# Kernel optimization log

Hardware: AMD Instinct MI355X
Metric: run time of the kernel (lower is better)

## Reference

```python
"""One inference step (1 layer) of a hybrid streaming encoder with parallel head groups.

Layer (pre-RMSNorm, plain residual adds, macaron):
  x = x + 0.5 * SwiGLU_1(rmsnorm(x))
  h = rmsnorm(x); u = h @ w_in   (single combined projection, columns split among head groups)
     GLA head group (4 heads, dk=64, dv=128): per-token causal gated linear attention,
         S_t = diag(a_t) S_{t-1} + k_t^T v_t,  o_t = q_t S_t,  a_t = sigmoid(low-rank(h_t))^(1/16)
         evaluated in blocks of CHUNK positions; per-head RMSNorm; swish output gate
     short-conv group (512 channels): B * causal_depthwise_conv3(C * h_c)
  x = x + concat([gla, conv]) @ w_out
  x = x + 0.5 * SwiGLU_2(rmsnorm(x))
final rmsnorm. 16 learned meta tokens are prepended to the prompt streams and dropped from y_prompt.

Inputs:
  x_prompt   (BATCH, SEQ, D_MODEL)       first frames of new streams (positions 0..SEQ-1)
  x_sample   (DEC_BATCH, DEC_SEQ, D_MODEL) next frames of running streams (positions PAST_LEN..)
  state_gla  (DEPTH, DEC_BATCH, N_GLA_HEADS, GLA_DK, GLA_DV)  carried GLA matrix state
  cache_conv (DEPTH, DEC_BATCH, CONV_W-1, D_CONV)              last 2 conv-input rows
  weights (leading DEPTH axis), meta (N_META, D_MODEL), norm_final (D_MODEL,)
Outputs (tuple):
  y_prompt        (BATCH, SEQ, D_MODEL)
  y_sample        (DEC_BATCH, DEC_SEQ, D_MODEL)
  new_state_gla_p (DEPTH, BATCH, N_GLA_HEADS, GLA_DK, GLA_DV)
  new_conv_p      (DEPTH, BATCH, CONV_W-1, D_CONV)
  new_state_gla_s (DEPTH, DEC_BATCH, N_GLA_HEADS, GLA_DK, GLA_DV)
  new_conv_s      (DEPTH, DEC_BATCH, CONV_W-1, D_CONV)
"""
import jax, jax.numpy as jnp
from jax import lax

D_MODEL = 1024
BATCH = 32
SEQ = 2048
DEPTH = 1
DEC_BATCH = 32
DEC_SEQ = 64

CHUNK = 64
N_META = 16
D_MIX = D_MODEL
D_GLA = D_MIX // 2
N_GLA_HEADS = 4
GLA_DV = D_GLA // N_GLA_HEADS
GLA_DK = GLA_DV // 2
D_GLA_K = N_GLA_HEADS * GLA_DK
GATE_RANK = 16
GATE_TAU = 16.0
D_CONV = D_MIX - D_GLA
CONV_W = 3
D_FF = 2816
EPS = 1e-6

SPLIT_POINTS = (
    D_GLA_K,
    2 * D_GLA_K,
    2 * D_GLA_K + D_GLA,
    2 * D_GLA_K + 2 * D_GLA,
    2 * D_GLA_K + 2 * D_GLA + GATE_RANK,
    2 * D_GLA_K + 2 * D_GLA + GATE_RANK + D_CONV,
    2 * D_GLA_K + 2 * D_GLA + GATE_RANK + 2 * D_CONV,
)
D_IN = 2 * D_GLA_K + 2 * D_GLA + GATE_RANK + 3 * D_CONV


def rms_norm(x, g):
    xf = x.astype(jnp.float32)
    y = xf * lax.rsqrt(jnp.mean(xf * xf, axis=-1, keepdims=True) + EPS)
    return (y * g.astype(jnp.float32)).astype(x.dtype)


def swiglu_ffn(x, w_up, w_down):
    gate, up = jnp.split(x @ w_up, 2, axis=-1)
    return (jax.nn.silu(gate) * up) @ w_down


def gla_blocked(q, k, v, log_a, s0, block):
    '''Per-token gated linear attention recurrence evaluated block by block.
    q, k, log_a: (B, L, H, DK) float32; v: (B, L, H, DV); s0: (B, H, DK, DV); L % block == 0.
    Returns o (B, L, H, DV) and final state (B, H, DK, DV).'''
    b, l, h, _ = q.shape
    dv = v.shape[-1]
    n = l // block

    def to_blocks(t):
        return jnp.moveaxis(t.reshape(b, n, block, h, t.shape[-1]), 1, 0)

    causal = jnp.tril(jnp.ones((block, block), dtype=bool))[None, :, :, None, None]

    def step(s, inp):
        qc, kc, vc, lc = inp
        g = jnp.cumsum(lc, axis=1)
        g_last = g[:, -1]
        diff = jnp.where(causal, g[:, :, None] - g[:, None, :], -jnp.inf)
        att = jnp.einsum('bihd,bjhd,bijhd->bijh', qc, kc, jnp.exp(diff))
        o_intra = jnp.einsum('bijh,bjhv->bihv', att, vc)
        o_inter = jnp.einsum('bihk,bhkv->bihv', qc * jnp.exp(g), s)
        s_new = jnp.exp(g_last)[..., None] * s + jnp.einsum(
            'bjhk,bjhv->bhkv', kc * jnp.exp(g_last[:, None] - g), vc)
        return s_new, o_intra + o_inter

    s_fin, o = lax.scan(step, s0, (to_blocks(q), to_blocks(k), to_blocks(v), to_blocks(log_a)))
    return jnp.moveaxis(o, 0, 1).reshape(b, l, h, dv), s_fin


def token_mix(h, s_gla, conv_buf, w_in, w_a2, b_a, g_head, w_conv, w_out):
    '''h: (B, L, D_MODEL) normalised; s_gla: (B, H, DK, DV); conv_buf: (B, CONV_W-1, D_CONV).'''
    b, l, _ = h.shape
    f32 = jnp.float32
    q, k, v, r, a_lr, gate_b, gate_c, hc = jnp.split(h @ w_in, SPLIT_POINTS, axis=-1)

    log_a = jax.nn.log_sigmoid((a_lr @ w_a2 + b_a).astype(f32)) / GATE_TAU
    qh = q.astype(f32).reshape(b, l, N_GLA_HEADS, GLA_DK) * GLA_DK ** -0.5
    kh = k.astype(f32).reshape(b, l, N_GLA_HEADS, GLA_DK)
    vh = v.astype(f32).reshape(b, l, N_GLA_HEADS, GLA_DV)
    lah = log_a.reshape(b, l, N_GLA_HEADS, GLA_DK)
    pad = (-l) % CHUNK
    front = lambda t: jnp.pad(t, ((0, 0), (pad, 0), (0, 0), (0, 0)))
    o, s_new = gla_blocked(front(qh), front(kh), front(vh), front(lah), s_gla.astype(f32), CHUNK)
    o = o[:, pad:]
    o = o * lax.rsqrt(jnp.mean(o * o, axis=-1, keepdims=True) + EPS) * g_head.astype(f32)
    o_gla = (o.reshape(b, l, D_GLA) * jax.nn.silu(r.astype(f32))).astype(h.dtype)

    u = gate_c * hc
    u_ext = jnp.concatenate([conv_buf.astype(u.dtype), u], axis=1)
    conv = sum(w_conv[i] * u_ext[:, i:i + l] for i in range(CONV_W))
    o_conv = gate_b * conv
    new_buf = u_ext[:, -(CONV_W - 1):]

    y = jnp.concatenate([o_gla, o_conv], axis=-1) @ w_out
    return y, s_new, new_buf


def layer(x, s_gla, conv_buf, n1, wu1, wd1, n2, w_in, w_a2, b_a, g_head, w_conv, w_out, n3, wu2, wd2):
    x = x + 0.5 * swiglu_ffn(rms_norm(x, n1), wu1, wd1)
    y, s_new, c_new = token_mix(rms_norm(x, n2), s_gla, conv_buf, w_in, w_a2, b_a, g_head, w_conv, w_out)
    x = x + y
    x = x + 0.5 * swiglu_ffn(rms_norm(x, n3), wu2, wd2)
    return x, s_new, c_new


def setup_inputs(seed: int = 0) -> dict:
    key = jax.random.key(seed)
    ks = jax.random.split(key, 20)
    f32 = jnp.float32
    nrm = lambda kk, shape, scale: jax.random.normal(kk, shape, f32) * scale
    gain = lambda kk, shape: 1.0 + 0.01 * jax.random.normal(kk, shape, f32)
    return {
        'x_prompt': nrm(ks[0], (BATCH, SEQ, D_MODEL), 1.0),
        'x_sample': nrm(ks[1], (DEC_BATCH, DEC_SEQ, D_MODEL), 1.0),
        'state_gla': nrm(ks[2], (DEPTH, DEC_BATCH, N_GLA_HEADS, GLA_DK, GLA_DV), 1.0),
        'cache_conv': nrm(ks[3], (DEPTH, DEC_BATCH, CONV_W - 1, D_CONV), 1.0),
        'meta': nrm(ks[4], (N_META, D_MODEL), 1.0),
        'norm_ffn1': gain(ks[5], (DEPTH, D_MODEL)),
        'w_up1': nrm(ks[6], (DEPTH, D_MODEL, 2 * D_FF), D_MODEL ** -0.5),
        'w_down1': nrm(ks[7], (DEPTH, D_FF, D_MODEL), D_FF ** -0.5),
        'norm_mix': gain(ks[8], (DEPTH, D_MODEL)),
        'w_in': nrm(ks[9], (DEPTH, D_MODEL, D_IN), D_MODEL ** -0.5),
        'w_a2': nrm(ks[10], (DEPTH, GATE_RANK, D_GLA_K), GATE_RANK ** -0.5),
        'b_a': nrm(ks[11], (DEPTH, D_GLA_K), 0.1),
        'g_head': gain(ks[12], (DEPTH, GLA_DV)),
        'w_conv': nrm(ks[13], (DEPTH, CONV_W, D_CONV), CONV_W ** -0.5),
        'w_out': nrm(ks[14], (DEPTH, D_MIX, D_MODEL), D_MIX ** -0.5),
        'norm_ffn2': gain(ks[15], (DEPTH, D_MODEL)),
        'w_up2': nrm(ks[16], (DEPTH, D_MODEL, 2 * D_FF), D_MODEL ** -0.5),
        'w_down2': nrm(ks[17], (DEPTH, D_FF, D_MODEL), D_FF ** -0.5),
        'norm_final': gain(ks[18], (D_MODEL,)),
    }


def reference(x_prompt, x_sample, state_gla, cache_conv, meta, norm_ffn1, w_up1, w_down1,
              norm_mix, w_in, w_a2, b_a, g_head, w_conv, w_out, norm_ffn2, w_up2, w_down2,
              norm_final):
    bp = x_prompt.shape[0]
    meta_b = jnp.broadcast_to(meta.astype(x_prompt.dtype)[None], (bp, N_META, D_MODEL))
    xp = jnp.concatenate([meta_b, x_prompt], axis=1)
    xs = x_sample
    s0_p = jnp.zeros((bp, N_GLA_HEADS, GLA_DK, GLA_DV), jnp.float32)
    c0_p = jnp.zeros((bp, CONV_W - 1, D_CONV), x_prompt.dtype)
    sp_l, cp_l, ss_l, cs_l = [], [], [], []
    for i in range(DEPTH):
        lw = (norm_ffn1[i], w_up1[i], w_down1[i], norm_mix[i], w_in[i], w_a2[i], b_a[i],
              g_head[i], w_conv[i], w_out[i], norm_ffn2[i], w_up2[i], w_down2[i])
        xp, sp, cp = layer(xp, s0_p, c0_p, *lw)
        xs, ss, cs = layer(xs, state_gla[i], cache_conv[i], *lw)
        sp_l.append(sp.astype(state_gla.dtype))
        cp_l.append(cp.astype(cache_conv.dtype))
        ss_l.append(ss.astype(state_gla.dtype))
        cs_l.append(cs.astype(cache_conv.dtype))
    y_prompt = rms_norm(xp[:, N_META:], norm_final)
    y_sample = rms_norm(xs, norm_final)
    return (y_prompt, y_sample, jnp.stack(sp_l), jnp.stack(cp_l), jnp.stack(ss_l), jnp.stack(cs_l))
```

## Files before the change

kernel.hip:

```cpp
#include <hip/hip_runtime.h>
#include <hip/hip_cooperative_groups.h>
#include <cstdio>
#include <cstdint>
namespace cg = cooperative_groups;
namespace pg8 {
#define PG8_LAS __attribute__((address_space(3)))
typedef unsigned short bf16_t;
typedef short bf16x8 __attribute__((ext_vector_type(8)));
typedef float f32x4 __attribute__((ext_vector_type(4)));
typedef unsigned u32x4 __attribute__((ext_vector_type(4)));
constexpr int BM = 256, BK = 64, HALF = 128, HTB = HALF * BK * 2  , STAGE_BYTES = 8 * HTB, NXCD = 8, WGM = 8;

__host__ __device__ __forceinline__ int lds_byte(int r, int c) { const int st = (r >> 4) * 2 + (c >> 5), rr = r & 15, cc = c & 31, ob = rr * 64 + cc * 2; return st * 1024 + (ob ^ (((ob >> 9) & 1) << 5)); }
__host__ __device__ __forceinline__ void stage_rc(int b, int& R, int& C) { const int st = b / 1024, sb = b % 1024, swz = sb ^ (((sb >> 9) & 1) << 5); R = (st >> 1) * 16 + swz / 64; C = (st & 1) * 32 + (swz % 64) / 2; }
__host__ __device__ __forceinline__ int perm32(int rho) { const int n = rho >> 4, i = rho & 15; return 8 * (i >> 2) + 4 * n + (i & 3); }

struct Unit { int pm, pn; };
struct Gemm { const bf16_t* A; const bf16_t* Bt; int M, N, K; };

struct StaticOrder {
    int nM, nN, nwg, G, c;
    __host__ __device__ void init(int M, int N, int G_, int c_) { nM = M / BM; nN = N / BM; nwg = nM * nN; G = G_; c = c_; }
    __host__ __device__ bool next(int i, Unit& u) const {
        const long L = (long)i * G + c; if (L >= nwg) return false;
// ... 114 lines not shown
    if constexpr (!ALIGN_EPI) { if (wr == 0) PG8_BAR; }
    PG8_BAR;
    if constexpr (Epi::AFTER_DRAIN) { E.fused(acc, cur, wr, wc, fr, fq, lds, wid, lane); S.done(cur); }
#undef PG8_SA
#undef PG8_SB
#undef PG8_STAGE
#undef PG8_LDA
#undef PG8_LDB
#undef PG8_MMA
#undef PG8_WAIT_V
#undef PG8_WAIT_L
#undef PG8_BAR
#undef PG8_SCHED
}
}
using pg8::bf16_t; using pg8::f32x4; using pg8::bf16x8; using pg8::u32x4; using pg8::Unit; using pg8::cvt_pk_bf16;
#define LAS __attribute__((address_space(3)))
typedef unsigned u32x2 __attribute__((ext_vector_type(2)));
typedef float f32x2 __attribute__((ext_vector_type(2)));
constexpr int DM = 1024, NBP = 32, SEQ = 2048, NMETA = 16, LP = SEQ + NMETA, NBS = 32, DSEQ = 64;
constexpr int MP = NBP * LP, MS = NBS * DSEQ, M = MP + MS;
constexpr int FF = 2816, NUP = 2 * FF, NIN = 3328, DIN = 3088;
constexpr int NH = 4, DK = 64, DV = 128;
constexpr float EPS = 1e-6f;
static_assert(M % 256 == 0, "M");
constexpr size_t OUT_YP = 0, OUT_YS = (size_t)NBP * SEQ * DM, OUT_SP = OUT_YS + (size_t)MS * DM, OUT_CP = OUT_SP + (size_t)NBP * NH * DK * DV,
                 OUT_SS = OUT_CP + (size_t)NBP * 2 * 512, OUT_CS = OUT_SS + (size_t)NBS * NH * DK * DV, OUT_END = OUT_CS + (size_t)NBS * 2 * 512;
constexpr size_t MiB = 1u << 20;
constexpr size_t WS_SS = 0, SS_STRIDE = 512 * 1024;
constexpr size_t WS_WUP1 = 2 * MiB, WS_WDN1 = 13 * MiB, WS_WIN = 19 * MiB, WS_WOUT = 26 * MiB, WS_WUP2 = 28 * MiB, WS_WDN2 = 39 * MiB;
constexpr size_t WS_XB = 48 * MiB;
constexpr size_t WS_ACT = 184 * MiB;
constexpr size_t WS_QK = 184 * MiB, WS_U = 450 * MiB, WS_LA = 517 * MiB;
constexpr size_t WS_MIX = 584 * MiB, WS_END = 718 * MiB;
static_assert(WS_ACT + (size_t)M * FF * 2 <= WS_MIX && WS_LA + (size_t)M * 256 * 4 <= WS_MIX && WS_U + (size_t)M * 512 * 2 <= WS_LA && WS_QK + (size_t)M * 2048 * 2 <= WS_U, "ws map");
static_assert(WS_XB + (size_t)M * DM * 2 <= WS_ACT && WS_MIX + (size_t)M * DM * 2 <= WS_END && WS_WDN2 + (size_t)DM * FF * 2 <= WS_XB, "ws map");

__device__ __forceinline__ const float* xin_row(const float* xp, const float* meta, const float* xs, int R) {
    if (R < MP) { const int b = R / LP, t = R - b * LP; return t < NMETA ? meta + (size_t)t * DM : xp + ((size_t)b * SEQ + (t - NMETA)) * DM; }
    return xs + (size_t)(R - MP) * DM;
}
__device__ __forceinline__ float* yout_row(float* out, int R) {
    if (R < MP) { const int b = R / LP, t = R - b * LP; return t < NMETA ? nullptr : out + ((size_t)b * SEQ + (t - NMETA)) * DM; }
    return out + OUT_YS + (size_t)(R - MP) * DM;
}
__device__ __forceinline__ float bf_lo(unsigned w) { return __uint_as_float(w << 16); }
__device__ __forceinline__ float bf_hi(unsigned w) { return __uint_as_float(w & 0xffff0000u); }
__device__ __forceinline__ float silu_f(float g) { return g * __builtin_amdgcn_rcpf(1.f + __expf(-g)); }
__device__ __forceinline__ float wave_sum(float v) {
#pragma unroll
    for (int o = 1; o < 64; o <<= 1) v += __shfl_xor(v, o);
    return v;
}

struct EpiUp {
    static constexpr bool PERM = true, AFTER_DRAIN = false;
    bf16_t* O; const float* ss;
    __device__ __forceinline__ void operator()(const f32x4 (&acc)[2][2][4][2], const Unit& u, int wr, int wc, int fr, int fq) const {
        const int row0 = u.pm * 256 + wr * 64 + fr, col0 = u.pn * 128 + wc * 32 + 8 * fq;
#pragma unroll
        for (int ai = 0; ai < 2; ++ai)
#pragma unroll
            for (int m = 0; m < 4; ++m) {
                const int row = row0 + ai * 128 + m * 16;
                const float rs = rsqrtf(ss[row] * (1.0f / DM) + EPS);
                float o[8];
#pragma unroll
                for (int n = 0; n < 2; ++n)
#pragma unroll
                    for (int j = 0; j < 4; ++j) { const float g = acc[ai][0][m][n][j] * rs, up = acc[ai][1][m][n][j] * rs; o[4 * n + j] = silu_f(g) * up; }
                u32x4 w; w.x = cvt_pk_bf16(o[0], o[1]); w.y = cvt_pk_bf16(o[2], o[3]); w.z = cvt_pk_bf16(o[4], o[5]); w.w = cvt_pk_bf16(o[6], o[7]);
                *(u32x4*)(O + (size_t)row * FF + col0) = w;
            }
    }
};
template <int MODE> struct EpiRes {
    static constexpr bool PERM = true, AFTER_DRAIN = false;
    const float *xp, *meta, *xs; bf16_t* XB; float* out; float* ss;
    __device__ __forceinline__ void operator()(const f32x4 (&acc)[2][2][4][2], const Unit& u, int wr, int wc, int fr, int fq) const {
        const float alpha = (MODE == 1) ? 1.0f : 0.5f;
#pragma unroll
        for (int ai = 0; ai < 2; ++ai)
#pragma unroll
            for (int m = 0; m < 4; ++m) {
                const int row = u.pm * 256 + ai * 128 + wr * 64 + m * 16 + fr;
                const float* xr = nullptr; float* yr = nullptr;
                if (MODE == 0) xr = xin_row(xp, meta, xs, row);
                if (MODE == 2) yr = yout_row(out, row);
                float sq = 0.f;
#pragma unroll
                for (int bj = 0; bj < 2; ++bj) {
                    const int col = u.pn * 256 + bj * 128 + wc * 32 + 8 * fq;
                    f32x4 b0, b1;
                    if (MODE == 0) { b0 = *(const f32x4*)(xr + col); b1 = *(const f32x4*)(xr + col + 4); }
                    else { const u32x4 w = *(const u32x4*)(XB + (size_t)row * DM + col);
                        b0 = (f32x4){bf_lo(w.x), bf_hi(w.x), bf_lo(w.y), bf_hi(w.y)}; b1 = (f32x4){bf_lo(w.z), bf_hi(w.z), bf_lo(w.w), bf_hi(w.w)}; }
                    const f32x4 v0 = b0 + acc[ai][bj][m][0] * alpha, v1 = b1 + acc[ai][bj][m][1] * alpha;
                    sq += (v0[0] * v0[0] + v0[1] * v0[1]) + (v0[2] * v0[2] + v0[3] * v0[3]) + (v1[0] * v1[0] + v1[1] * v1[1]) + (v1[2] * v1[2] + v1[3] * v1[3]);
                    if (MODE < 2) { u32x4 w; w.x = cvt_pk_bf16(v0[0], v0[1]); w.y = cvt_pk_bf16(v0[2], v0[3]); w.z = cvt_pk_bf16(v1[0], v1[1]); w.w = cvt_pk_bf16(v1[2], v1[3]);
                        *(u32x4*)(XB + (size_t)row * DM + col) = w; }
                    else if (yr) { *(f32x4*)(yr + col) = v0; *(f32x4*)(yr + col + 4) = v1; }
                }
                sq += __shfl_xor(sq, 16); sq += __shfl_xor(sq, 32);
                if (fq == 0) unsafeAtomicAdd(ss + row, sq);
            }
    }
};
__device__ __forceinline__ float log_sigmoid_f(float z) { const float e = __expf(-fabsf(z)); return fminf(z, 0.f) - __logf(1.f + e); }
struct EpiWin {
    static constexpr bool PERM = true, AFTER_DRAIN = false;
    bf16_t* QK; bf16_t* U; float* LA; const float* ss; const float* b_a;
    __device__ __forceinline__ void operator()(const f32x4 (&acc)[2][2][4][2], const Unit& u, int wr, int wc, int fr, int fq) const {
        const int pn = u.pn;
#pragma unroll
        for (int ai = 0; ai < 2; ++ai)
#pragma unroll
            for (int m = 0; m < 4; ++m) {
                const int row = u.pm * 256 + ai * 128 + wr * 64 + m * 16 + fr;
                const float rs = rsqrtf(ss[row] * (1.0f / DM) + EPS);
                if (pn < 8) {
                    const float sc = (pn == 0) ? rs * 0.125f : rs;
#pragma unroll
                    for (int bj = 0; bj < 2; ++bj) { const f32x4 v0 = acc[ai][bj][m][0] * sc, v1 = acc[ai][bj][m][1] * sc;
                        u32x4 w; w.x = cvt_pk_bf16(v0[0], v0[1]); w.y = cvt_pk_bf16(v0[2], v0[3]); w.z = cvt_pk_bf16(v1[0], v1[1]); w.w = cvt_pk_bf16(v1[2], v1[3]);
                        *(u32x4*)(QK + (size_t)row * 2048 + pn * 256 + bj * 128 + wc * 32 + 8 * fq) = w; }
                } else if (pn < 12) {
                    const float r2 = rs * rs;
                    const f32x4 v0 = acc[ai][0][m][0] * acc[ai][1][m][0] * r2, v1 = acc[ai][0][m][1] * acc[ai][1][m][1] * r2;
                    u32x4 w; w.x = cvt_pk_bf16(v0[0], v0[1]); w.y = cvt_pk_bf16(v0[2], v0[3]); w.z = cvt_pk_bf16(v1[0], v1[1]); w.w = cvt_pk_bf16(v1[2], v1[3]);
                    *(u32x4*)(U + (size_t)row * 512 + (pn - 8) * 128 + wc * 32 + 8 * fq) = w;
                } else {
#pragma unroll
                    for (int bj = 0; bj < 2; ++bj)
#pragma unroll
// ... 30 lines not shown
    constexpr int NITEMS = 2 * I_UP + 2 * I_DN + I_IN + I_OUT;
    bf16_t* WUP1 = (bf16_t*)(a.ws + WS_WUP1); bf16_t* WDN1 = (bf16_t*)(a.ws + WS_WDN1); bf16_t* WIN = (bf16_t*)(a.ws + WS_WIN);
    bf16_t* WOUT = (bf16_t*)(a.ws + WS_WOUT); bf16_t* WUP2 = (bf16_t*)(a.ws + WS_WUP2); bf16_t* WDN2 = (bf16_t*)(a.ws + WS_WDN2);
    for (int it = gw; it < NITEMS; it += NGW) {
        int r = it;
        if (r < 2 * I_UP) { const bool second = r >= I_UP; if (second) r -= I_UP; const int nblk = NUP / 32, kb = r / nblk, nb = r % nblk;
            tr_item(second ? a.wu2 : a.wu1, NUP, up_src_col(32 * nb), second ? a.n3 : a.n1, second ? WUP2 : WUP1, DM, 32 * nb, 64 * kb, scr, lane); continue; }
        r -= 2 * I_UP;
        if (r < 2 * I_DN) { const bool second = r >= I_DN; if (second) r -= I_DN; const int nblk = DM / 32, kb = r / nblk, nb = r % nblk;
            tr_item(second ? a.wd2 : a.wd1, DM, 32 * nb, nullptr, second ? WDN2 : WDN1, FF, 32 * nb, 64 * kb, scr, lane); continue; }
        r -= 2 * I_DN;
        if (r < I_IN) { const int nblk = 3072 / 32, kb = r / nblk, nb = r % nblk;
            tr_item(a.win, DIN, win_src_col(32 * nb), a.n2, WIN, DM, 32 * nb, 64 * kb, scr, lane); continue; }
        r -= I_IN;
        { const int nblk = DM / 32, kb = r / nblk, nb = r % nblk; tr_item(a.wout, DM, 32 * nb, nullptr, WOUT, DM, 32 * nb, 64 * kb, scr, lane); }
    }
    for (int e = gw * 64 + lane; e < 256 * DM; e += NGW * 64) { const int n = e >> 10, k = e & 1023; const float* wr_ = a.win + (size_t)k * DIN + 1536; float s = 0.f;
#pragma unroll
        for (int r = 0; r < 16; ++r) s += wr_[r] * a.wa2[r * 256 + n];
        s *= a.n2[k]; const unsigned short b = (unsigned short)(cvt_pk_bf16(s, 0.f) & 0xffffu); WIN[(size_t)(3072 + n) * DM + k] = b; }
    bf16_t* XB = (bf16_t*)(a.ws + WS_XB); float* ss0 = (float*)(a.ws + WS_SS);
    for (int R = gw; R < M; R += NGW) {
        const f32x4* xr = (const f32x4*)xin_row(a.xp, a.meta, a.xs, R) + lane; f32x4 v[4]; float s = 0.f;
#pragma unroll
        for (int j = 0; j < 4; ++j) { v[j] = xr[64 * j]; s += (v[j][0] * v[j][0] + v[j][1] * v[j][1]) + (v[j][2] * v[j][2] + v[j][3] * v[j][3]); }
        s = wave_sum(s);
        u32x2* o8 = (u32x2*)(XB + (size_t)R * DM) + lane;
#pragma unroll
        for (int j = 0; j < 4; ++j) { u32x2 w; w.x = cvt_pk_bf16(v[j][0], v[j][1]); w.y = cvt_pk_bf16(v[j][2], v[j][3]); o8[64 * j] = w; }
        if (lane == 0) { ss0[R] = s; ss0[R + SS_STRIDE / 4] = 0.f; ss0[R + 2 * (SS_STRIDE / 4)] = 0.f; ss0[R + 3 * (SS_STRIDE / 4)] = 0.f; }
    }
}

struct GlaArgs { const bf16_t* QK; const float* LA; const bf16_t* U; bf16_t* MIX; const float* state_in; const float* cache_conv; const float* g_head; const float* w_conv; float* out; };
constexpr int RS = 144;
constexpr int VRS = 272;
constexpr int L_G = 0, L_VR = 16384, L_QT = 0, L_ATT = 9216, L_KT = 18432, L_KTT = 27648, L_G2 = 36864, L_EGL = 53248, L_SSQ = 53504, L_VT = 54016, L_ST = 72448, ST_BYTES = 128 * RS;
__device__ __forceinline__ bf16x8 ldf(LAS const unsigned char* base, int row, int ks, int fq) { return *(const LAS bf16x8*)(base + row * RS + ks * 64 + fq * 16); }
__device__ __forceinline__ void gla_unit(const GlaArgs& a, LAS unsigned char* lds, int unit, int tid, int wave, int lane) {
    const bool samp = unit >= 128; const int s = (unit & 127) >> 2, h = unit & 3;
    const int L = samp ? DSEQ : LP; const int row0 = samp ? MP + s * DSEQ : s * LP;
    const int fr = lane & 15, fq = lane >> 4, rb = wave & 3, vh = wave >> 2;
    LAS float* G = (LAS float*)(lds + L_G); LAS float* G2 = (LAS float*)(lds + L_G2); LAS float* EGL = (LAS float*)(lds + L_EGL); LAS float* SSQ = (LAS float*)(lds + L_SSQ);
    f32x4 Sacc[4], gh[4];
    const size_t sbase = (size_t)(s * NH + h) * DK * DV;
#pragma unroll
    for (int vt = 0; vt < 4; ++vt) { const int v = 64 * vh + 16 * vt + fr;
#pragma unroll
        for (int jj = 0; jj < 4; ++jj) Sacc[vt][jj] = samp ? a.state_in[sbase + (size_t)(16 * rb + 4 * fq + jj) * DV + v] : 0.f;
        u32x2 w; w.x = cvt_pk_bf16(Sacc[vt][0], Sacc[vt][1]); w.y = cvt_pk_bf16(Sacc[vt][2], Sacc[vt][3]);
        *(LAS u32x2*)(lds + L_ST + v * RS + (16 * rb + 4 * fq) * 2) = w;
        gh[vt] = *(const f32x4*)(a.g_head + 64 * vh + 16 * vt + 4 * fq); }
    const int lt = tid >> 3, ld0 = (tid & 7) * 8;
    const int vt_t = tid >> 4, vc = tid & 15;
    u32x4 pq, pk, pv0, pv1; f32x4 pl0, pl1;
    const u32x4 z4 = (u32x4){0u, 0u, 0u, 0u}; const f32x4 zf = (f32x4){0.f, 0.f, 0.f, 0.f};
#define GLA_ISSUE(T0) do { \
        const int tq_ = (T0) + lt; if (tq_ < L) { const bf16_t* p_ = a.QK + (size_t)(row0 + tq_) * 2048 + h * 64 + ld0; pq = *(const u32x4*)p_; pk = *(const u32x4*)(p_ + 256); } else { pq = z4; pk = z4; } \
        const int ta_ = (T0) + vt_t; if (ta_ < L) { pv0 = *(const u32x4*)(a.QK + (size_t)(row0 + ta_) * 2048 + 512 + h * 128 + vc * 8); pl0 = *(const f32x4*)(a.LA + (size_t)(row0 + ta_) * 256 + h * 64 + vc * 4); } else { pv0 = z4; pl0 = zf; } \
        const int tb_ = ta_ + 32; if (tb_ < L) { pv1 = *(const u32x4*)(a.QK + (size_t)(row0 + tb_) * 2048 + 512 + h * 128 + vc * 8); pl1 = *(const f32x4*)(a.LA + (size_t)(row0 + tb_) * 256 + h * 64 + vc * 4); } else { pv1 = z4; pl1 = zf; } \
    } while (0)
    GLA_ISSUE(0);
    const int nch = (L + 63) >> 6;
    for (int c = 0; c < nch; ++c) {
        const int t0 = c * 64, cur = c & 1;
        __syncthreads();
        *(LAS f32x4*)(G + vt_t * 64 + vc * 4) = pl0; *(LAS f32x4*)(G + (vt_t + 32) * 64 + vc * 4) = pl1;
        *(LAS u32x4*)(lds + L_VR + vt_t * VRS + vc * 16) = pv0; *(LAS u32x4*)(lds + L_VR + (vt_t + 32) * VRS + vc * 16) = pv1;
        __syncthreads();
        { const int d = tid & 63; float run = 0.f;
            for (int t = 0; t < 8 * wave; ++t) run += G[t * 64 + d];
#pragma unroll
            for (int e = 0; e < 8; ++e) { run += G[(8 * wave + e) * 64 + d]; G2[(8 * wave + e) * 64 + d] = run; }
            if (wave == 7) EGL[d] = __expf(run); }
        { const int v = tid & 127, tg = tid >> 7; unsigned w[8];
#pragma unroll
            for (int e = 0; e < 8; ++e) { const unsigned lo = *(const LAS unsigned short*)(lds + L_VR + (16 * tg + 2 * e) * VRS + v * 2), hi = *(const LAS unsigned short*)(lds + L_VR + (16 * tg + 2 * e + 1) * VRS + v * 2); w[e] = lo | (hi << 16); }
            *(LAS u32x4*)(lds + L_VT + v * RS + tg * 32) = (u32x4){w[0], w[1], w[2], w[3]}; *(LAS u32x4*)(lds + L_VT + v * RS + tg * 32 + 16) = (u32x4){w[4], w[5], w[6], w[7]}; }
        __syncthreads();
        { const f32x4 g0 = *(const LAS f32x4*)(G2 + lt * 64 + ld0), g1 = *(const LAS f32x4*)(G2 + lt * 64 + ld0 + 4);
            const float gq[8] = {g0[0], g0[1], g0[2], g0[3], g1[0], g1[1], g1[2], g1[3]};
            const float qv[8] = {bf_lo(pq.x), bf_hi(pq.x), bf_lo(pq.y), bf_hi(pq.y), bf_lo(pq.z), bf_hi(pq.z), bf_lo(pq.w), bf_hi(pq.w)};
            const float kv[8] = {bf_lo(pk.x), bf_hi(pk.x), bf_lo(pk.y), bf_hi(pk.y), bf_lo(pk.z), bf_hi(pk.z), bf_lo(pk.w), bf_hi(pk.w)};
            float qt[8], kt[8];
#pragma unroll
            for (int e = 0; e < 8; ++e) { qt[e] = qv[e] * __expf(gq[e]); kt[e] = kv[e] * __expf(-gq[e]); }
            *(LAS u32x4*)(lds + L_QT + lt * RS + ld0 * 2) = (u32x4){cvt_pk_bf16(qt[0], qt[1]), cvt_pk_bf16(qt[2], qt[3]), cvt_pk_bf16(qt[4], qt[5]), cvt_pk_bf16(qt[6], qt[7])};
            *(LAS u32x4*)(lds + L_KT + lt * RS + ld0 * 2) = (u32x4){cvt_pk_bf16(kt[0], kt[1]), cvt_pk_bf16(kt[2], kt[3]), cvt_pk_bf16(kt[4], kt[5]), cvt_pk_bf16(kt[6], kt[7])}; }
        if (c + 1 < nch) GLA_ISSUE(t0 + 64);
        const int orow = t0 + 16 * rb + fr; const bool ovalid = orow < L;
        u32x2 rg[4];
#pragma unroll
        for (int vt = 0; vt < 4; ++vt) rg[vt] = ovalid ? *(const u32x2*)(a.QK + (size_t)(row0 + orow) * 2048 + 1024 + h * 128 + 64 * vh + 16 * vt + 4 * fq) : (u32x2){0u, 0u};
        __syncthreads();
        { const int d = tid & 63; unsigned w[4];
#pragma unroll
            for (int e = 0; e < 4; ++e) { const unsigned lo = *(const LAS unsigned short*)(lds + L_KT + (8 * wave + 2 * e) * RS + d * 2), hi = *(const LAS unsigned short*)(lds + L_KT + (8 * wave + 2 * e + 1) * RS + d * 2); w[e] = lo | (hi << 16); }
            *(LAS u32x4*)(lds + L_KTT + d * RS + wave * 16) = (u32x4){w[0], w[1], w[2], w[3]}; }
#pragma unroll
        for (int tt = 0; tt < 2; ++tt) { const int tile = 2 * wave + tt, ib = tile >> 2, jb = tile & 3; f32x4 acc = zf;
            if (jb <= ib) {
#pragma unroll
                for (int ks = 0; ks < 2; ++ks) acc = __builtin_amdgcn_mfma_f32_16x16x32_bf16(ldf(lds + L_KT, 16 * jb + fr, ks, fq), ldf(lds + L_QT, 16 * ib + fr, ks, fq), acc, 0, 0, 0);
                if (jb == ib) {
#pragma unroll
                    for (int jj = 0; jj < 4; ++jj) if (4 * fq + jj > fr) acc[jj] = 0.f; } }
            u32x2 w; w.x = cvt_pk_bf16(acc[0], acc[1]); w.y = cvt_pk_bf16(acc[2], acc[3]);
            *(LAS u32x2*)(lds + L_ATT + (16 * ib + fr) * RS + (16 * jb + 4 * fq) * 2) = w; }
        __syncthreads();
        f32x4 o[4]; float sq = 0.f;
        { const bf16x8 ya0 = ldf(lds + L_ATT, 16 * rb + fr, 0, fq), ya1 = ldf(lds + L_ATT, 16 * rb + fr, 1, fq), ya2 = ldf(lds + L_QT, 16 * rb + fr, 0, fq), ya3 = ldf(lds + L_QT, 16 * rb + fr, 1, fq);
            const bf16x8 kx0 = ldf(lds + L_KTT, 16 * rb + fr, 0, fq), kx1 = ldf(lds + L_KTT, 16 * rb + fr, 1, fq);
            const f32x4 eg = *(const LAS f32x4*)(EGL + 16 * rb + 4 * fq);
            LAS const unsigned char* STc = lds + L_ST + cur * ST_BYTES; LAS unsigned char* STn = lds + L_ST + (cur ^ 1) * ST_BYTES;
#pragma unroll
            for (int vt = 0; vt < 4; ++vt) { const int v0 = 64 * vh + 16 * vt;
                const bf16x8 vx0 = ldf(lds + L_VT, v0 + fr, 0, fq), vx1 = ldf(lds + L_VT, v0 + fr, 1, fq), sx0 = ldf(STc, v0 + fr, 0, fq), sx1 = ldf(STc, v0 + fr, 1, fq);
                f32x4 acc = zf;
                acc = __builtin_amdgcn_mfma_f32_16x16x32_bf16(vx0, ya0, acc, 0, 0, 0); acc = __builtin_amdgcn_mfma_f32_16x16x32_bf16(vx1, ya1, acc, 0, 0, 0);
                acc = __builtin_amdgcn_mfma_f32_16x16x32_bf16(sx0, ya2, acc, 0, 0, 0); acc = __builtin_amdgcn_mfma_f32_16x16x32_bf16(sx1, ya3, acc, 0, 0, 0);
                o[vt] = acc; sq += (acc[0] * acc[0] + acc[1] * acc[1]) + (acc[2] * acc[2] + acc[3] * acc[3]);
                f32x4 sa = Sacc[vt];
                sa = __builtin_amdgcn_mfma_f32_16x16x32_bf16(kx0, vx0, sa, 0, 0, 0); sa = __builtin_amdgcn_mfma_f32_16x16x32_bf16(kx1, vx1, sa, 0, 0, 0);
                sa = sa * eg; Sacc[vt] = sa;
                u32x2 w; w.x = cvt_pk_bf16(sa[0], sa[1]); w.y = cvt_pk_bf16(sa[2], sa[3]);
                *(LAS u32x2*)(STn + (v0 + fr) * RS + (16 * rb + 4 * fq) * 2) = w; } }
        sq += __shfl_xor(sq, 16); sq += __shfl_xor(sq, 32);
        if (fq == 0) SSQ[vh * 64 + 16 * rb + fr] = sq;
        __syncthreads();
        { const float rs = rsqrtf((SSQ[16 * rb + fr] + SSQ[64 + 16 * rb + fr]) * (1.0f / DV) + EPS);
            if (ovalid) {
#pragma unroll
                for (int vt = 0; vt < 4; ++vt) { const float r0 = bf_lo(rg[vt].x), r1 = bf_hi(rg[vt].x), r2 = bf_lo(rg[vt].y), r3 = bf_hi(rg[vt].y);
                    u32x2 w; w.x = cvt_pk_bf16(o[vt][0] * rs * gh[vt][0] * silu_f(r0), o[vt][1] * rs * gh[vt][1] * silu_f(r1)); w.y = cvt_pk_bf16(o[vt][2] * rs * gh[vt][2] * silu_f(r2), o[vt][3] * rs * gh[vt][3] * silu_f(r3));
                    *(u32x2*)(a.MIX + (size_t)(row0 + orow) * DM + h * 128 + 64 * vh + 16 * vt + 4 * fq) = w; } } }
    }
#undef GLA_ISSUE
    float* sout = a.out + (samp ? OUT_SS : OUT_SP) + sbase;
#pragma unroll
    for (int vt = 0; vt < 4; ++vt)
#pragma unroll
        for (int jj = 0; jj < 4; ++jj) sout[(size_t)(16 * rb + 4 * fq + jj) * DV + 64 * vh + 16 * vt + fr] = Sacc[vt][jj];
    __syncthreads();
}
__device__ __forceinline__ void conv_pass(const GlaArgs& a, int gtid, int nthreads) {
    for (int item = gtid; item < M * 64; item += nthreads) {
        const int R = item >> 6, c8 = (item & 63) * 8;
        int b, t, L; bool samp = R >= MP;
        if (!samp) { b = R / LP; t = R - b * LP; L = LP; } else { const int r2 = R - MP; b = r2 >> 6; t = r2 & 63; L = DSEQ; }
        float u2[8], u1[8], u0[8], bb[8];
        { const u32x4 w = *(const u32x4*)(a.U + (size_t)R * 512 + c8); u2[0] = bf_lo(w.x); u2[1] = bf_hi(w.x); u2[2] = bf_lo(w.y); u2[3] = bf_hi(w.y); u2[4] = bf_lo(w.z); u2[5] = bf_hi(w.z); u2[6] = bf_lo(w.w); u2[7] = bf_hi(w.w); }
        if (t >= 1) { const u32x4 w = *(const u32x4*)(a.U + (size_t)(R - 1) * 512 + c8); u1[0] = bf_lo(w.x); u1[1] = bf_hi(w.x); u1[2] = bf_lo(w.y); u1[3] = bf_hi(w.y); u1[4] = bf_lo(w.z); u1[5] = bf_hi(w.z); u1[6] = bf_lo(w.w); u1[7] = bf_hi(w.w); }
        else {
#pragma unroll
            for (int j = 0; j < 8; ++j) u1[j] = samp ? a.cache_conv[((size_t)b * 2 + 1) * 512 + c8 + j] : 0.f; }
        if (t >= 2) { const u32x4 w = *(const u32x4*)(a.U + (size_t)(R - 2) * 512 + c8); u0[0] = bf_lo(w.x); u0[1] = bf_hi(w.x); u0[2] = bf_lo(w.y); u0[3] = bf_hi(w.y); u0[4] = bf_lo(w.z); u0[5] = bf_hi(w.z); u0[6] = bf_lo(w.w); u0[7] = bf_hi(w.w); }
        else {
#pragma unroll
            for (int j = 0; j < 8; ++j) u0[j] = samp ? a.cache_conv[((size_t)b * 2 + t) * 512 + c8 + j] : 0.f; }
        { const u32x4 w = *(const u32x4*)(a.QK + (size_t)R * 2048 + 1536 + c8); bb[0] = bf_lo(w.x); bb[1] = bf_hi(w.x); bb[2] = bf_lo(w.y); bb[3] = bf_hi(w.y); bb[4] = bf_lo(w.z); bb[5] = bf_hi(w.z); bb[6] = bf_lo(w.w); bb[7] = bf_hi(w.w); }
        float o[8];
#pragma unroll
        for (int j = 0; j < 8; ++j) o[j] = bb[j] * (a.w_conv[c8 + j] * u0[j] + a.w_conv[512 + c8 + j] * u1[j] + a.w_conv[1024 + c8 + j] * u2[j]);
        u32x4 w; w.x = cvt_pk_bf16(o[0], o[1]); w.y = cvt_pk_bf16(o[2], o[3]); w.z = cvt_pk_bf16(o[4], o[5]); w.w = cvt_pk_bf16(o[6], o[7]);
        *(u32x4*)(a.MIX + (size_t)R * DM + 512 + c8) = w;
        if (t >= L - 2) { float* oc = a.out + (samp ? OUT_CS : OUT_CP) + ((size_t)b * 2 + (t - (L - 2))) * 512 + c8;
            *(f32x4*)oc = (f32x4){u2[0], u2[1], u2[2], u2[3]}; *(f32x4*)(oc + 4) = (f32x4){u2[4], u2[5], u2[6], u2[7]}; }
    }
}
__device__ __forceinline__ void final_norm(float* out, const float* ss3, const float* gfin, int gw, int NGW, int lane) {
    constexpr int NR = NBP * SEQ + MS;
    f32x4 g[4];
#pragma unroll
    for (int j = 0; j < 4; ++j) g[j] = ((const f32x4*)gfin)[lane + 64 * j];
    for (int Rp = gw; Rp < NR; Rp += NGW) {
        int R; if (Rp < NBP * SEQ) { const int b = Rp >> 11, t = Rp & 2047; R = b * LP + NMETA + t; } else R = MP + (Rp - NBP * SEQ);
        const float rs = rsqrtf(ss3[R] * (1.0f / DM) + EPS);
        f32x4* yr = (f32x4*)(out + (size_t)Rp * DM) + lane;
#pragma unroll
        for (int j = 0; j < 4; ++j) { f32x4 v = yr[64 * j]; v = v * rs * g[j]; yr[64 * j] = v; }
    }
}

struct Args { const float* in[19]; float* out; unsigned char* ws; int ph_lo, ph_hi; };
constexpr int LDS_BYTES = 147456;
__global__ void __launch_bounds__(512, 2) fwd_kernel(Args args) {
    extern __shared__ __attribute__((aligned(16))) unsigned char lds_raw[];
    LAS unsigned char* lds = (LAS unsigned char*)lds_raw;
    cg::grid_group grid = cg::this_grid();
    const int tid = threadIdx.x, lane = tid & 63, wave = __builtin_amdgcn_readfirstlane(tid >> 6);
    const int G = gridDim.x, bx = blockIdx.x;
    const int gw = bx * 8 + wave, NGW = G * 8;
    unsigned char* ws = args.ws;
    const float *x_prompt = args.in[0], *x_sample = args.in[1], *state_gla = args.in[2], *cache_conv = args.in[3], *meta = args.in[4], *norm_ffn1 = args.in[5], *w_up1 = args.in[6], *w_down1 = args.in[7],
                *norm_mix = args.in[8], *w_in = args.in[9], *w_a2 = args.in[10], *b_a = args.in[11], *g_head = args.in[12], *w_conv = args.in[13], *w_out = args.in[14], *norm_ffn2 = args.in[15],
                *w_up2 = args.in[16], *w_down2 = args.in[17], *norm_final = args.in[18];
    bf16_t* XB = (bf16_t*)(ws + WS_XB); bf16_t* ACT = (bf16_t*)(ws + WS_ACT); bf16_t* QK = (bf16_t*)(ws + WS_QK); bf16_t* U = (bf16_t*)(ws + WS_U); float* LA = (float*)(ws + WS_LA); bf16_t* MIX = (bf16_t*)(ws + WS_MIX);
    float* ss0 = (float*)(ws + WS_SS); float* ss1 = ss0 + SS_STRIDE / 4; float* ss2 = ss1 + SS_STRIDE / 4; float* ss3 = ss2 + SS_STRIDE / 4;
    const int lo = args.ph_lo, hi = args.ph_hi;
#define IN(k) (lo <= (k) && (k) < hi)
#define SEAM(k) do { if (IN(k) && IN((k) + 1)) { asm volatile("s_waitcnt vmcnt(0) lgkmcnt(0)" ::: "memory"); grid.sync(); __builtin_amdgcn_fence(__ATOMIC_ACQUIRE, "agent"); asm volatile("s_waitcnt vmcnt(0)" ::: "memory"); } } while (0)
    if (IN(0)) {
        P0Args pa{x_prompt, x_sample, meta, norm_ffn1, w_up1, w_down1, norm_mix, w_in, w_a2, w_out, norm_ffn2, w_up2, w_down2, ws};
        p0_prologue(pa, lds, gw, NGW, wave, lane);
    }
    SEAM(0);
    if (IN(1)) {
        pg8::Gemm g{XB, (const bf16_t*)(ws + WS_WUP1), M, NUP, DM}; pg8::StaticOrder S; S.init(M, NUP, G, bx);
        EpiUp E{ACT, ss0};
        pg8::gemm_phase<EpiUp, pg8::StaticOrder, true, true>(lds, g, S, E);
    }
    SEAM(1);
    if (IN(2)) {
        pg8::Gemm g{ACT, (const bf16_t*)(ws + WS_WDN1), M, DM, FF}; pg8::StaticOrder S; S.init(M, DM, G, bx);
        EpiRes<0> E{x_prompt, meta, x_sample, XB, args.out, ss1};
        pg8::gemm_phase<EpiRes<0>, pg8::StaticOrder, true, true>(lds, g, S, E);
    }
    SEAM(2);
    if (IN(3)) {
        pg8::Gemm g{XB, (const bf16_t*)(ws + WS_WIN), M, NIN, DM}; pg8::StaticOrder S; S.init(M, NIN, G, bx);
        EpiWin E{QK, U, LA, ss1, b_a};
        pg8::gemm_phase<EpiWin, pg8::StaticOrder, true, true>(lds, g, S, E);
    }
    SEAM(3);
    if (IN(4)) {
        GlaArgs ga{QK, LA, U, MIX, state_gla, cache_conv, g_head, w_conv, args.out};
        for (int unit = bx; unit < 256; unit += G) gla_unit(ga, lds, unit, tid, wave, lane);
        conv_pass(ga, bx * 512 + tid, G * 512);
    }
    SEAM(4);
    if (IN(5)) {
        pg8::Gemm g{MIX, (const bf16_t*)(ws + WS_WOUT), M, DM, DM}; pg8::StaticOrder S; S.init(M, DM, G, bx);
        EpiRes<1> E{x_prompt, meta, x_sample, XB, args.out, ss2};
        pg8::gemm_phase<EpiRes<1>, pg8::StaticOrder, true, true>(lds, g, S, E);
    }
    SEAM(5);
    if (IN(6)) {
        pg8::Gemm g{XB, (const bf16_t*)(ws + WS_WUP2), M, NUP, DM}; pg8::StaticOrder S; S.init(M, NUP, G, bx);
        EpiUp E{ACT, ss2};
        pg8::gemm_phase<EpiUp, pg8::StaticOrder, true, true>(lds, g, S, E);
    }
    SEAM(6);
    if (IN(7)) {
        pg8::Gemm g{ACT, (const bf16_t*)(ws + WS_WDN2), M, DM, FF}; pg8::StaticOrder S; S.init(M, DM, G, bx);
        EpiRes<2> E{x_prompt, meta, x_sample, XB, args.out, ss3};
        pg8::gemm_phase<EpiRes<2>, pg8::StaticOrder, true, true>(lds, g, S, E);
    }
    SEAM(7);
    if (IN(8)) final_norm(args.out, ss3, norm_final, gw, NGW, lane);
#undef IN
#undef SEAM
}

#ifndef N_LAUNCH_MODE
#define N_LAUNCH_MODE 1
#endif
extern "C" void kernel_launch(void* const* d_in, const int* in_sizes, int n_in, void* d_out, int out_size, void* d_ws, size_t ws_size, hipStream_t stream) {
    static int grid = 0;
    if (grid == 0) {
        if (n_in != 19 || ws_size < WS_END || (size_t)out_size != OUT_END) { fprintf(stderr, "kernel_launch: unexpected sizes n_in %d ws %zu out %d\n", n_in, ws_size, out_size); grid = -1; return; }
        int dev = 0, cus = 0, per_cu = 0;
        hipGetDevice(&dev); hipDeviceGetAttribute(&cus, hipDeviceAttributeMultiprocessorCount, dev);
        if (hipFuncSetAttribute((const void*)fwd_kernel, hipFuncAttributeMaxDynamicSharedMemorySize, LDS_BYTES) != hipSuccess) { fprintf(stderr, "kernel_launch: hipFuncSetAttribute failed\n"); grid = -1; return; }
        if (hipOccupancyMaxActiveBlocksPerMultiprocessor(&per_cu, (const void*)fwd_kernel, 512, LDS_BYTES) != hipSuccess || per_cu < 1) { fprintf(stderr, "kernel_launch: occupancy query says %d\n", per_cu); per_cu = 1; }
        (void)hipGetLastError();
        grid = cus * per_cu;
    }
    if (grid < 0) return;
    Args a{};
    for (int i = 0; i < 19; ++i) a.in[i] = (const float*)d_in[i];
    a.out = (float*)d_out; a.ws = (unsigned char*)d_ws;
#if N_LAUNCH_MODE == 1
    a.ph_lo = 0; a.ph_hi = 9;
    void* kargs[] = {&a};
    hipError_t e = hipLaunchCooperativeKernel((const void*)fwd_kernel, dim3(grid), dim3(512), kargs, LDS_BYTES, stream);
    if (e != hipSuccess) fprintf(stderr, "cooperative launch failed: %s (grid %d)\n", hipGetErrorString(e), grid);
#else
    for (int p = 0; p < 9; ++p) { a.ph_lo = p; a.ph_hi = p + 1; hipLaunchKernelGGL(fwd_kernel, dim3(grid), dim3(512), LDS_BYTES, stream, a); }
#endif
}
```

Measured before the change: 3.550 ms.

## Restructure GLA chunk pipeline, parallel gate scan, and fp32 output path via bf16 residual

The GLA chunk loop now prefetches the next chunk's Q/K/V/gates and the current chunk's output-gate values earlier, using clamped unconditional loads. Tails are zeroed at staging time, and invalid rows write to a dummy workspace buffer instead of taking a branch. The per-column gate cumsum is now a per-wave segmented scan plus a segment-sum combine, replacing the serial prefix loop. The last residual GEMM writes bf16 XB instead of fp32 output, and final_norm reads that bf16 and writes normalized fp32 once, which halves epilogue writes but rounds the last residual to bf16. When the grid is 256, conv work is confined to the upper 128 blocks so it overlaps GLA units on the others.

```diff
diff --git a/kernel.hip b/kernel.hip
--- a/kernel.hip
+++ b/kernel.hip
@@ -170,7 +170,7 @@
 constexpr size_t WS_XB = 48 * MiB;
 constexpr size_t WS_ACT = 184 * MiB;
 constexpr size_t WS_QK = 184 * MiB, WS_U = 450 * MiB, WS_LA = 517 * MiB;
-constexpr size_t WS_MIX = 584 * MiB, WS_END = 718 * MiB;
+constexpr size_t WS_MIX = 584 * MiB, WS_DUMMY = 718 * MiB, WS_END = 719 * MiB;
 static_assert(WS_ACT + (size_t)M * FF * 2 <= WS_MIX && WS_LA + (size_t)M * 256 * 4 <= WS_MIX && WS_U + (size_t)M * 512 * 2 <= WS_LA && WS_QK + (size_t)M * 2048 * 2 <= WS_U, "ws map");
 static_assert(WS_XB + (size_t)M * DM * 2 <= WS_ACT && WS_MIX + (size_t)M * DM * 2 <= WS_END && WS_WDN2 + (size_t)DM * FF * 2 <= WS_XB, "ws map");
 
@@ -222,9 +222,8 @@
 #pragma unroll
             for (int m = 0; m < 4; ++m) {
                 const int row = u.pm * 256 + ai * 128 + wr * 64 + m * 16 + fr;
-                const float* xr = nullptr; float* yr = nullptr;
+                const float* xr = nullptr;
                 if (MODE == 0) xr = xin_row(xp, meta, xs, row);
-                if (MODE == 2) yr = yout_row(out, row);
                 float sq = 0.f;
 #pragma unroll
                 for (int bj = 0; bj < 2; ++bj) {
@@ -235,9 +234,8 @@
                         b0 = (f32x4){bf_lo(w.x), bf_hi(w.x), bf_lo(w.y), bf_hi(w.y)}; b1 = (f32x4){bf_lo(w.z), bf_hi(w.z), bf_lo(w.w), bf_hi(w.w)}; }
                     const f32x4 v0 = b0 + acc[ai][bj][m][0] * alpha, v1 = b1 + acc[ai][bj][m][1] * alpha;
                     sq += (v0[0] * v0[0] + v0[1] * v0[1]) + (v0[2] * v0[2] + v0[3] * v0[3]) + (v1[0] * v1[0] + v1[1] * v1[1]) + (v1[2] * v1[2] + v1[3] * v1[3]);
-                    if (MODE < 2) { u32x4 w; w.x = cvt_pk_bf16(v0[0], v0[1]); w.y = cvt_pk_bf16(v0[2], v0[3]); w.z = cvt_pk_bf16(v1[0], v1[1]); w.w = cvt_pk_bf16(v1[2], v1[3]);
+                    { u32x4 w; w.x = cvt_pk_bf16(v0[0], v0[1]); w.y = cvt_pk_bf16(v0[2], v0[3]); w.z = cvt_pk_bf16(v1[0], v1[1]); w.w = cvt_pk_bf16(v1[2], v1[3]);
                         *(u32x4*)(XB + (size_t)row * DM + col) = w; }
-                    else if (yr) { *(f32x4*)(yr + col) = v0; *(f32x4*)(yr + col + 4) = v1; }
                 }
                 sq += __shfl_xor(sq, 16); sq += __shfl_xor(sq, 32);
                 if (fq == 0) unsafeAtomicAdd(ss + row, sq);
@@ -334,10 +332,10 @@
     }
 }
 
-struct GlaArgs { const bf16_t* QK; const float* LA; const bf16_t* U; bf16_t* MIX; const float* state_in; const float* cache_conv; const float* g_head; const float* w_conv; float* out; };
+struct GlaArgs { const bf16_t* QK; const float* LA; const bf16_t* U; bf16_t* MIX; const float* state_in; const float* cache_conv; const float* g_head; const float* w_conv; float* out; bf16_t* dummy; };
 constexpr int RS = 144;
 constexpr int VRS = 272;
-constexpr int L_G = 0, L_VR = 16384, L_QT = 0, L_ATT = 9216, L_KT = 18432, L_KTT = 27648, L_G2 = 36864, L_EGL = 53248, L_SSQ = 53504, L_VT = 54016, L_ST = 72448, ST_BYTES = 128 * RS;
+constexpr int L_G = 0, L_VR = 16384, L_QT = 0, L_ATT = 9216, L_KT = 18432, L_KTT = 27648, L_G2 = 36864, L_EGL = 53248, L_SSQ = 53504, L_VT = 54016, L_ST = 72448, ST_BYTES = 128 * RS, L_SEG = 109312, L_QR = 111360, L_KR = 119552;
 __device__ __forceinline__ bf16x8 ldf(LAS const unsigned char* base, int row, int ks, int fq) { return *(const LAS bf16x8*)(base + row * RS + ks * 64 + fq * 16); }
 __device__ __forceinline__ void gla_unit(const GlaArgs& a, LAS unsigned char* lds, int unit, int tid, int wave, int lane) {
     const bool samp = unit >= 128; const int s = (unit & 127) >> 2, h = unit & 3;
@@ -355,45 +353,63 @@
         gh[vt] = *(const f32x4*)(a.g_head + 64 * vh + 16 * vt + 4 * fq); }
     const int lt = tid >> 3, ld0 = (tid & 7) * 8;
     const int vt_t = tid >> 4, vc = tid & 15;
-    u32x4 pq, pk, pv0, pv1; f32x4 pl0, pl1;
+    u32x4 pq, pk, pv0, pv1; f32x4 pl0, pl1; u32x2 rg0, rg1, rg2, rg3;
     const u32x4 z4 = (u32x4){0u, 0u, 0u, 0u}; const f32x4 zf = (f32x4){0.f, 0.f, 0.f, 0.f};
-#define GLA_ISSUE(T0) do { \
-        const int tq_ = (T0) + lt; if (tq_ < L) { const bf16_t* p_ = a.QK + (size_t)(row0 + tq_) * 2048 + h * 64 + ld0; pq = *(const u32x4*)p_; pk = *(const u32x4*)(p_ + 256); } else { pq = z4; pk = z4; } \
-        const int ta_ = (T0) + vt_t; if (ta_ < L) { pv0 = *(const u32x4*)(a.QK + (size_t)(row0 + ta_) * 2048 + 512 + h * 128 + vc * 8); pl0 = *(const f32x4*)(a.LA + (size_t)(row0 + ta_) * 256 + h * 64 + vc * 4); } else { pv0 = z4; pl0 = zf; } \
-        const int tb_ = ta_ + 32; if (tb_ < L) { pv1 = *(const u32x4*)(a.QK + (size_t)(row0 + tb_) * 2048 + 512 + h * 128 + vc * 8); pl1 = *(const f32x4*)(a.LA + (size_t)(row0 + tb_) * 256 + h * 64 + vc * 4); } else { pv1 = z4; pl1 = zf; } \
-    } while (0)
-    GLA_ISSUE(0);
+#define GL16(dst, ptr) dst = *(const u32x4*)(ptr)
+#define GL16F(dst, ptr) dst = *(const f32x4*)(ptr)
+#define GL8(dst, ptr) dst = *(const u32x2*)(ptr)
+#define GLA_ISSUE_P(T0) do { \
+        const int tq_ = min((T0) + lt, L - 1), ta_ = min((T0) + vt_t, L - 1), tb_ = min((T0) + vt_t + 32, L - 1); \
+        const bf16_t* p_ = a.QK + (size_t)(row0 + tq_) * 2048 + h * 64 + ld0; GL16(pq, p_); GL16(pk, p_ + 256); \
+        GL16(pv0, a.QK + (size_t)(row0 + ta_) * 2048 + 512 + h * 128 + vc * 8); GL16F(pl0, a.LA + (size_t)(row0 + ta_) * 256 + h * 64 + vc * 4); \
+        GL16(pv1, a.QK + (size_t)(row0 + tb_) * 2048 + 512 + h * 128 + vc * 8); GL16F(pl1, a.LA + (size_t)(row0 + tb_) * 256 + h * 64 + vc * 4); } while (0)
+#define GLA_ISSUE_R(T0) do { const bf16_t* r_ = a.QK + (size_t)(row0 + min((T0) + 16 * rb + fr, L - 1)) * 2048 + 1024 + h * 128 + 64 * vh + 4 * fq; \
+        GL8(rg0, r_); GL8(rg1, r_ + 16); GL8(rg2, r_ + 32); GL8(rg3, r_ + 48); } while (0)
+#define GLA_STAGE(T0) do { \
+        if ((T0) + lt >= L) { pq = z4; pk = z4; } \
+        if ((T0) + vt_t >= L) { pv0 = z4; pl0 = zf; } \
+        if ((T0) + vt_t + 32 >= L) { pv1 = z4; pl1 = zf; } \
+        *(LAS f32x4*)(G + vt_t * 64 + vc * 4) = pl0; *(LAS f32x4*)(G + (vt_t + 32) * 64 + vc * 4) = pl1; \
+        *(LAS u32x4*)(lds + L_VR + vt_t * VRS + vc * 16) = pv0; *(LAS u32x4*)(lds + L_VR + (vt_t + 32) * VRS + vc * 16) = pv1; \
+        *(LAS u32x4*)(lds + L_QR + tid * 16) = pq; *(LAS u32x4*)(lds + L_KR + tid * 16) = pk; } while (0)
+    GLA_ISSUE_P(0); GLA_STAGE(0);
     const int nch = (L + 63) >> 6;
     for (int c = 0; c < nch; ++c) {
         const int t0 = c * 64, cur = c & 1;
         __syncthreads();
-        *(LAS f32x4*)(G + vt_t * 64 + vc * 4) = pl0; *(LAS f32x4*)(G + (vt_t + 32) * 64 + vc * 4) = pl1;
-        *(LAS u32x4*)(lds + L_VR + vt_t * VRS + vc * 16) = pv0; *(LAS u32x4*)(lds + L_VR + (vt_t + 32) * VRS + vc * 16) = pv1;
-        __syncthreads();
-        { const int d = tid & 63; float run = 0.f;
-            for (int t = 0; t < 8 * wave; ++t) run += G[t * 64 + d];
-#pragma unroll
-            for (int e = 0; e < 8; ++e) { run += G[(8 * wave + e) * 64 + d]; G2[(8 * wave + e) * 64 + d] = run; }
-            if (wave == 7) EGL[d] = __expf(run); }
+        GLA_ISSUE_R(t0); GLA_ISSUE_P(t0 + 64);
+        { const int d = tid & 63; float c8[8];
+#pragma unroll
+            for (int e = 0; e < 8; ++e) c8[e] = G[(8 * wave + e) * 64 + d];
+#pragma unroll
+            for (int e = 1; e < 8; ++e) c8[e] += c8[e - 1];
+#pragma unroll
+            for (int e = 0; e < 8; ++e) G2[(8 * wave + e) * 64 + d] = c8[e];
+            ((LAS float*)(lds + L_SEG))[wave * 64 + d] = c8[7]; }
         { const int v = tid & 127, tg = tid >> 7; unsigned w[8];
 #pragma unroll
             for (int e = 0; e < 8; ++e) { const unsigned lo = *(const LAS unsigned short*)(lds + L_VR + (16 * tg + 2 * e) * VRS + v * 2), hi = *(const LAS unsigned short*)(lds + L_VR + (16 * tg + 2 * e + 1) * VRS + v * 2); w[e] = lo | (hi << 16); }
             *(LAS u32x4*)(lds + L_VT + v * RS + tg * 32) = (u32x4){w[0], w[1], w[2], w[3]}; *(LAS u32x4*)(lds + L_VT + v * RS + tg * 32 + 16) = (u32x4){w[4], w[5], w[6], w[7]}; }
         __syncthreads();
-        { const f32x4 g0 = *(const LAS f32x4*)(G2 + lt * 64 + ld0), g1 = *(const LAS f32x4*)(G2 + lt * 64 + ld0 + 4);
+        { f32x4 g0 = *(const LAS f32x4*)(G2 + lt * 64 + ld0), g1 = *(const LAS f32x4*)(G2 + lt * 64 + ld0 + 4);
+            { const LAS float* SEG = (const LAS float*)(lds + L_SEG) + ld0; const int seg = lt >> 3; f32x4 t0 = zf, t1 = zf;
+#pragma unroll
+                for (int s8 = 0; s8 < 8; ++s8) { const f32x4 a0 = *(const LAS f32x4*)(SEG + s8 * 64), a1 = *(const LAS f32x4*)(SEG + s8 * 64 + 4);
+                    if (s8 < seg) { g0 += a0; g1 += a1; } t0 += a0; t1 += a1; }
+                if (lt == 63) { f32x4 e0, e1;
+#pragma unroll
+                    for (int j = 0; j < 4; ++j) { e0[j] = __expf(t0[j]); e1[j] = __expf(t1[j]); }
+                    *(LAS f32x4*)(EGL + ld0) = e0; *(LAS f32x4*)(EGL + ld0 + 4) = e1; } }
             const float gq[8] = {g0[0], g0[1], g0[2], g0[3], g1[0], g1[1], g1[2], g1[3]};
-            const float qv[8] = {bf_lo(pq.x), bf_hi(pq.x), bf_lo(pq.y), bf_hi(pq.y), bf_lo(pq.z), bf_hi(pq.z), bf_lo(pq.w), bf_hi(pq.w)};
-            const float kv[8] = {bf_lo(pk.x), bf_hi(pk.x), bf_lo(pk.y), bf_hi(pk.y), bf_lo(pk.z), bf_hi(pk.z), bf_lo(pk.w), bf_hi(pk.w)};
+            const u32x4 rq = *(const LAS u32x4*)(lds + L_QR + tid * 16), rk = *(const LAS u32x4*)(lds + L_KR + tid * 16);
+            const float qv[8] = {bf_lo(rq.x), bf_hi(rq.x), bf_lo(rq.y), bf_hi(rq.y), bf_lo(rq.z), bf_hi(rq.z), bf_lo(rq.w), bf_hi(rq.w)};
+            const float kv[8] = {bf_lo(rk.x), bf_hi(rk.x), bf_lo(rk.y), bf_hi(rk.y), bf_lo(rk.z), bf_hi(rk.z), bf_lo(rk.w), bf_hi(rk.w)};
             float qt[8], kt[8];
 #pragma unroll
             for (int e = 0; e < 8; ++e) { qt[e] = qv[e] * __expf(gq[e]); kt[e] = kv[e] * __expf(-gq[e]); }
             *(LAS u32x4*)(lds + L_QT + lt * RS + ld0 * 2) = (u32x4){cvt_pk_bf16(qt[0], qt[1]), cvt_pk_bf16(qt[2], qt[3]), cvt_pk_bf16(qt[4], qt[5]), cvt_pk_bf16(qt[6], qt[7])};
             *(LAS u32x4*)(lds + L_KT + lt * RS + ld0 * 2) = (u32x4){cvt_pk_bf16(kt[0], kt[1]), cvt_pk_bf16(kt[2], kt[3]), cvt_pk_bf16(kt[4], kt[5]), cvt_pk_bf16(kt[6], kt[7])}; }
-        if (c + 1 < nch) GLA_ISSUE(t0 + 64);
         const int orow = t0 + 16 * rb + fr; const bool ovalid = orow < L;
-        u32x2 rg[4];
-#pragma unroll
-        for (int vt = 0; vt < 4; ++vt) rg[vt] = ovalid ? *(const u32x2*)(a.QK + (size_t)(row0 + orow) * 2048 + 1024 + h * 128 + 64 * vh + 16 * vt + 4 * fq) : (u32x2){0u, 0u};
         __syncthreads();
         { const int d = tid & 63; unsigned w[4];
 #pragma unroll
@@ -431,13 +447,21 @@
         if (fq == 0) SSQ[vh * 64 + 16 * rb + fr] = sq;
         __syncthreads();
         { const float rs = rsqrtf((SSQ[16 * rb + fr] + SSQ[64 + 16 * rb + fr]) * (1.0f / DV) + EPS);
-            if (ovalid) {
+            GLA_STAGE(t0 + 64);
+            const u32x2 rg[4] = {rg0, rg1, rg2, rg3};
+            bf16_t* mrow = ovalid ? a.MIX + (size_t)(row0 + orow) * DM + h * 128 + 64 * vh + 4 * fq : a.dummy + tid * 64;
+            {
 #pragma unroll
                 for (int vt = 0; vt < 4; ++vt) { const float r0 = bf_lo(rg[vt].x), r1 = bf_hi(rg[vt].x), r2 = bf_lo(rg[vt].y), r3 = bf_hi(rg[vt].y);
                     u32x2 w; w.x = cvt_pk_bf16(o[vt][0] * rs * gh[vt][0] * silu_f(r0), o[vt][1] * rs * gh[vt][1] * silu_f(r1)); w.y = cvt_pk_bf16(o[vt][2] * rs * gh[vt][2] * silu_f(r2), o[vt][3] * rs * gh[vt][3] * silu_f(r3));
-                    *(u32x2*)(a.MIX + (size_t)(row0 + orow) * DM + h * 128 + 64 * vh + 16 * vt + 4 * fq) = w; } } }
-    }
-#undef GLA_ISSUE
+                    *(u32x2*)(mrow + 16 * vt) = w; } } }
+    }
+#undef GLA_ISSUE_P
+#undef GLA_ISSUE_R
+#undef GLA_STAGE
+#undef GL16
+#undef GL16F
+#undef GL8
     float* sout = a.out + (samp ? OUT_SS : OUT_SP) + sbase;
 #pragma unroll
     for (int vt = 0; vt < 4; ++vt)
@@ -470,17 +494,16 @@
             *(f32x4*)oc = (f32x4){u2[0], u2[1], u2[2], u2[3]}; *(f32x4*)(oc + 4) = (f32x4){u2[4], u2[5], u2[6], u2[7]}; }
     }
 }
-__device__ __forceinline__ void final_norm(float* out, const float* ss3, const float* gfin, int gw, int NGW, int lane) {
+__device__ __forceinline__ void final_norm(float* out, const bf16_t* XB, const float* ss3, const float* gfin, int gw, int NGW, int lane) {
     constexpr int NR = NBP * SEQ + MS;
-    f32x4 g[4];
-#pragma unroll
-    for (int j = 0; j < 4; ++j) g[j] = ((const f32x4*)gfin)[lane + 64 * j];
+    f32x4 g0 = ((const f32x4*)gfin)[2 * lane], g1 = ((const f32x4*)gfin)[2 * lane + 1], g2 = ((const f32x4*)gfin)[128 + 2 * lane], g3 = ((const f32x4*)gfin)[128 + 2 * lane + 1];
     for (int Rp = gw; Rp < NR; Rp += NGW) {
         int R; if (Rp < NBP * SEQ) { const int b = Rp >> 11, t = Rp & 2047; R = b * LP + NMETA + t; } else R = MP + (Rp - NBP * SEQ);
         const float rs = rsqrtf(ss3[R] * (1.0f / DM) + EPS);
-        f32x4* yr = (f32x4*)(out + (size_t)Rp * DM) + lane;
-#pragma unroll
-        for (int j = 0; j < 4; ++j) { f32x4 v = yr[64 * j]; v = v * rs * g[j]; yr[64 * j] = v; }
+        const u32x4 w0 = *((const u32x4*)(XB + (size_t)R * DM) + lane), w1 = *((const u32x4*)(XB + (size_t)R * DM) + 64 + lane);
+        f32x4* yr = (f32x4*)(out + (size_t)Rp * DM);
+        yr[2 * lane] = (f32x4){bf_lo(w0.x), bf_hi(w0.x), bf_lo(w0.y), bf_hi(w0.y)} * rs * g0; yr[2 * lane + 1] = (f32x4){bf_lo(w0.z), bf_hi(w0.z), bf_lo(w0.w), bf_hi(w0.w)} * rs * g1;
+        yr[128 + 2 * lane] = (f32x4){bf_lo(w1.x), bf_hi(w1.x), bf_lo(w1.y), bf_hi(w1.y)} * rs * g2; yr[128 + 2 * lane + 1] = (f32x4){bf_lo(w1.z), bf_hi(w1.z), bf_lo(w1.w), bf_hi(w1.w)} * rs * g3;
     }
 }
 
@@ -526,9 +549,10 @@
     }
     SEAM(3);
     if (IN(4)) {
-        GlaArgs ga{QK, LA, U, MIX, state_gla, cache_conv, g_head, w_conv, args.out};
+        GlaArgs ga{QK, LA, U, MIX, state_gla, cache_conv, g_head, w_conv, args.out, (bf16_t*)(ws + WS_DUMMY)};
         for (int unit = bx; unit < 256; unit += G) gla_unit(ga, lds, unit, tid, wave, lane);
-        conv_pass(ga, bx * 512 + tid, G * 512);
+        if (G == 256) { if (bx >= 128) conv_pass(ga, (bx - 128) * 512 + tid, 128 * 512); }
+        else conv_pass(ga, bx * 512 + tid, G * 512);
     }
     SEAM(4);
     if (IN(5)) {
@@ -549,7 +573,7 @@
         pg8::gemm_phase<EpiRes<2>, pg8::StaticOrder, true, true>(lds, g, S, E);
     }
     SEAM(7);
-    if (IN(8)) final_norm(args.out, ss3, norm_final, gw, NGW, lane);
+    if (IN(8)) final_norm(args.out, XB, ss3, norm_final, gw, NGW, lane);
 #undef IN
 #undef SEAM
 }
```

After: 3.396 ms. -4.3%, faster.
